# Performance work log

Measured on AMD Instinct MI355X. Metric: run time of the kernel, lower is better.

Reference implementation:

```python
import math
import jax
import jax.numpy as jnp
from jax import lax
import numpy as np

D_MODEL = 1024
BATCH = 16
SEQ = 256
DEPTH = 2
DEC_BATCH = 8
DEC_SEQ = 4096
PAST_LEN = 512

GRID_W = 64
N_EVEN = (DEPTH + 1) // 2
N_ODD = DEPTH // 2
EPS = 1e-6
NEG_INF = -1e30
QBLK = 128
ROPE_THETA = 10000.0

D_SSD = D_MODEL
SSD_HEADDIM = 64
SSD_HEADS = D_SSD // SSD_HEADDIM
SSD_GROUPS = 4
SSD_HPG = SSD_HEADS // SSD_GROUPS
SSD_STATE = 128
SSD_CHUNK = 128
D_CONV = 5
CONV_CH = D_SSD + 2 * SSD_GROUPS * SSD_STATE
D_POOL = D_MODEL
POOL_WINDOWS = (2, 4, 8, 16)
POOL_GROUP = D_POOL // len(POOL_WINDOWS)
IN_EVEN = D_SSD + CONV_CH + 2 * SSD_HEADS + 2 * D_POOL
DIFF_HEADS = 8
DIFF_HD = 64
W_DIFF = DIFF_HEADS * 2 * DIFF_HD
WIN_HEADS = 16
WIN_KV = 4
WIN_GROUP = WIN_HEADS // WIN_KV
WIN_HD = 64
WINDOW = 128
WIN_BLK = 128
W_WIN = WIN_HEADS * WIN_HD
IN_ODD = 4 * W_DIFF + 2 * W_WIN + 2 * WIN_KV * WIN_HD


def rmsnorm(x, g=None):
    xf = x.astype(jnp.float32)
    y = (xf * lax.rsqrt(jnp.mean(xf * xf, axis=-1, keepdims=True) + EPS)).astype(x.dtype)
    return y if g is None else y * g


def split_cols(u, sizes):
    offs = np.cumsum(sizes)[:-1].tolist()
    return jnp.split(u, offs, axis=-1)


def split_blocks(a, axis):
    t = a.shape[axis]
    a = a.reshape(a.shape[:axis] + (t // QBLK, QBLK) + a.shape[axis + 1:])
    return jnp.moveaxis(a, axis, 0)


def merge_blocks(a, axis):
    a = jnp.moveaxis(a, 0, axis)
    return a.reshape(a.shape[:axis] + (a.shape[axis] * a.shape[axis + 1],) + a.shape[axis + 2:])


def ada_mod(cvec, w, b):
    m = (jax.nn.silu(cvec) @ w + b)[:, None, :]
    return jnp.split(m, 3, axis=-1)


def modulated_norm(x, shift, scale):
    return rmsnorm(x) * (1 + scale) + shift


def axial_rope_tables(t_len, d):
    n_rows = t_len // GRID_W
    row = jnp.repeat(jnp.arange(n_rows), GRID_W).astype(jnp.float32)
    col = jnp.tile(jnp.arange(GRID_W), n_rows).astype(jnp.float32)
    nf = d // 4
    inv = ROPE_THETA ** (-jnp.arange(nf, dtype=jnp.float32) / nf)
    ang = jnp.stack([row[:, None] * inv, col[:, None] * inv], axis=1)
    return jnp.cos(ang), jnp.sin(ang)


def apply_axial_rope(x, cos, sin):
    nf = cos.shape[-1]
    shp = x.shape
    xr = x.reshape(shp[:-1] + (2, 2, nf))
    x1, x2 = xr[..., 0, :], xr[..., 1, :]
    c, s = cos.astype(x.dtype), sin.astype(x.dtype)
    out = jnp.stack([x1 * c - x2 * s, x2 * c + x1 * s], axis=-2)
    return out.reshape(shp)


def centred_dwconv(x, w, b):
    pad = D_CONV // 2
    y = lax.conv_general_dilated(x, w[:, None, :], window_strides=(1,), padding=[(pad, pad)],
                                 dimension_numbers=('NWC', 'WIO', 'NWC'),
                                 feature_group_count=x.shape[-1])
    return y + b


def ssd_scan(x, dt, A, Bm, Cm, h0):
    bsz, t_len = x.shape[:2]
    nc = t_len // SSD_CHUNK

    def chunk(a):
        return a.reshape((bsz, nc, SSD_CHUNK) + a.shape[2:])

    a = chunk(dt.astype(jnp.float32) * A.astype(jnp.float32))
    xdt = chunk(x * dt[..., None])
    Bc, Cc = chunk(Bm), chunk(Cm)
    a_cs = jnp.cumsum(a, axis=2)
    a_cs_t = jnp.moveaxis(a_cs, 2, -1)
    seg = a_cs_t[..., :, None] - a_cs_t[..., None, :]
    lower = jnp.tril(jnp.ones((SSD_CHUNK, SSD_CHUNK), dtype=bool))
    l_mat = jnp.exp(jnp.where(lower, seg, NEG_INF))
    cb = jnp.einsum('bclgn,bcsgn->bcgls', Cc, Bc)
    y_diag = jnp.einsum('bcgrls,bcsgrp->bclgrp', cb[:, :, :, None] * l_mat, xdt)
    decay_to_end = jnp.exp(a_cs[:, :, -1:] - a_cs)
    states = jnp.einsum('bclgn,bclgr,bclgrp->bcgrpn', Bc, decay_to_end, xdt)
    chunk_decay = jnp.exp(a_cs[:, :, -1])

    def step(h, inp):
        st, dec = inp
        return h * dec[..., None, None] + st, h

    h_final, h_prev = lax.scan(step, h0.astype(states.dtype),
                               (jnp.moveaxis(states, 1, 0), jnp.moveaxis(chunk_decay, 1, 0)))
    h_prev = jnp.moveaxis(h_prev, 0, 1)
    y_off = jnp.einsum('bclgn,bcgrpn,bclgr->bclgrp', Cc, h_prev, jnp.exp(a_cs))
    y = (y_diag + y_off).reshape(x.shape)
    return y.astype(x.dtype), h_final.astype(x.dtype)


def pool_mixer(xb, pool_w, pool_scale):
    bsz, t_len, _ = xb.shape
    ng = len(POOL_WINDOWS)
    xg = xb.reshape(bsz, t_len, ng, POOL_GROUP).astype(jnp.float32)
    cs = jnp.concatenate([jnp.zeros((bsz, 1, ng, POOL_GROUP), jnp.float32), jnp.cumsum(xg, axis=1)], axis=1)
    win = np.array(POOL_WINDOWS)
    left = win // 2
    right = win - 1 - left
    t = jnp.arange(t_len)
    lo = jnp.clip(t[None, :] - left[:, None], 0, t_len)
    hi = jnp.clip(t[None, :] + right[:, None] + 1, 0, t_len)
    gi = jnp.arange(ng)[:, None]
    s = cs[:, hi, gi] - cs[:, lo, gi]
    mean = s / (hi - lo).astype(jnp.float32)[None, :, :, None]
    pooled = (jnp.moveaxis(mean, 1, 2) - xg).astype(xb.dtype)
    y = jnp.einsum('btgc,gcd->btgd', pooled, pool_w).reshape(bsz, t_len, D_POOL)
    return y * pool_scale


def even_mixer(h, w_in, conv_w, conv_b, A_log, dt_bias, D_skip, norm_g, pool_w, pool_scale, w_out, h0_fwd, h0_bwd):
    bsz, t_len, _ = h.shape
    u = h @ w_in
    z_a, xbc, dt_raw, z_b, x_b = split_cols(u, [D_SSD, CONV_CH, 2 * SSD_HEADS, D_POOL, D_POOL])
    xbc = jax.nn.silu(centred_dwconv(xbc, conv_w, conv_b))
    xs, Bm, Cm = split_cols(xbc, [D_SSD, SSD_GROUPS * SSD_STATE, SSD_GROUPS * SSD_STATE])
    xs = xs.reshape(bsz, t_len, SSD_GROUPS, SSD_HPG, SSD_HEADDIM)
    Bm = Bm.reshape(bsz, t_len, SSD_GROUPS, SSD_STATE)
    Cm = Cm.reshape(bsz, t_len, SSD_GROUPS, SSD_STATE)
    dt = jax.nn.softplus(dt_raw.reshape(bsz, t_len, 2, SSD_GROUPS, SSD_HPG)
                         + dt_bias.reshape(2, SSD_GROUPS, SSD_HPG))
    A = -jnp.exp(A_log.reshape(2, SSD_GROUPS, SSD_HPG))

    def to_grp(s):
        return s.reshape(bsz, SSD_GROUPS, SSD_HPG, SSD_HEADDIM, SSD_STATE)

    def flip(a):
        return jnp.flip(a, axis=1)

    y_f, h_f = ssd_scan(xs, dt[:, :, 0], A[0], Bm, Cm, to_grp(h0_fwd))
    y_b, h_b = ssd_scan(flip(xs), flip(dt[:, :, 1]), A[1], flip(Bm), flip(Cm), to_grp(h0_bwd))
    y = y_f + flip(y_b) + xs * D_skip.reshape(SSD_GROUPS, SSD_HPG, 1)
    y_ssd = rmsnorm(y.reshape(bsz, t_len, D_SSD) * jax.nn.silu(z_a), norm_g)
    y_pool = pool_mixer(x_b, pool_w, pool_scale) * jax.nn.silu(z_b)
    out = jnp.concatenate([y_ssd, y_pool], axis=-1) @ w_out
    return (out,
            h_f.reshape(bsz, SSD_HEADS, SSD_HEADDIM, SSD_STATE),
            h_b.reshape(bsz, SSD_HEADS, SSD_HEADDIM, SSD_STATE))


def odd_project(h, w_in):
    bsz, t_len, _ = h.shape
    u = h @ w_in
    qc, kc, vc, zc, qd, kd, vd, zd = split_cols(
        u, [W_DIFF, W_DIFF, W_DIFF, W_DIFF, W_WIN, WIN_KV * WIN_HD, WIN_KV * WIN_HD, W_WIN])
    qc = qc.reshape(bsz, t_len, DIFF_HEADS, 2, DIFF_HD).transpose(0, 2, 3, 1, 4)
    kc = kc.reshape(bsz, t_len, DIFF_HEADS, 2, DIFF_HD).transpose(0, 2, 3, 1, 4)
    vc = vc.reshape(bsz, t_len, DIFF_HEADS, 2 * DIFF_HD).transpose(0, 2, 1, 3)
    qd = qd.reshape(bsz, t_len, WIN_KV, WIN_GROUP, WIN_HD).transpose(0, 2, 3, 1, 4)
    kd = kd.reshape(bsz, t_len, WIN_KV, WIN_HD).transpose(0, 2, 1, 3)
    vd = vd.reshape(bsz, t_len, WIN_KV, WIN_HD).transpose(0, 2, 1, 3)
    return qc, kc, vc, zc, qd, kd, vd, zd


def diff_lambda(lam_params, layer_idx):
    lam_init = 0.8 - 0.6 * math.exp(-0.3 * layer_idx)
    lq1, lk1, lq2, lk2 = lam_params[0], lam_params[1], lam_params[2], lam_params[3]
    lam = (jnp.exp(jnp.sum(lq1 * lk1).astype(jnp.float32))
           - jnp.exp(jnp.sum(lq2 * lk2).astype(jnp.float32)) + lam_init)
    return lam, lam_init


def diff_attention(q, k, v, lam):
    scale = DIFF_HD ** -0.5

    def block(qb):
        s = jnp.einsum('bhiqd,bhikd->bhiqk', qb, k).astype(jnp.float32) * scale
        p = jax.nn.softmax(s, axis=-1)
        attn = p[:, :, 0] - lam * p[:, :, 1]
        return jnp.einsum('bhqk,bhkv->bhqv', attn.astype(v.dtype), v)

    out = lax.map(block, split_blocks(q, axis=3))
    return merge_blocks(out, axis=2)


def sink_attention(q, k, v, sink):
    scale = WIN_HD ** -0.5
    sk = sink.astype(jnp.float32)[None, :, :, None, None]

    def block(qb):
        s = jnp.einsum('bkgqd,bkld->bkgql', qb, k).astype(jnp.float32) * scale
        logits = jnp.concatenate([s, jnp.broadcast_to(sk, s.shape[:-1] + (1,))], axis=-1)
        p = jax.nn.softmax(logits, axis=-1)[..., :-1]
        return jnp.einsum('bkgql,bkld->bkgqd', p.astype(v.dtype), v)

    out = lax.map(block, split_blocks(q, axis=3))
    return merge_blocks(out, axis=3)


def window_sink_attention(q, k, v, k_ctx, v_ctx, sink):
    t_len = q.shape[3]
    nb = t_len // WIN_BLK
    n_ctx = k_ctx.shape[2]
    scale = WIN_HD ** -0.5
    pad = ((0, 0), (0, 0), (WIN_BLK, WIN_BLK), (0, 0))
    k_pad = jnp.pad(k, pad)
    v_pad = jnp.pad(v, pad)
    sk = sink.astype(jnp.float32)[None, :, :, None, None]

    def block(i):
        start = i * WIN_BLK
        qb = lax.dynamic_slice_in_dim(q, start, WIN_BLK, axis=3)
        kw = lax.dynamic_slice_in_dim(k_pad, start, 3 * WIN_BLK, axis=2)
# ... rest of the reference not shown
```

## Files before the change

### kernel.hip

```cpp
#include <hip/hip_runtime.h>
#include <hip/hip_cooperative_groups.h>
#include <cstdio>
#include <cstdint>
namespace cg = cooperative_groups;

#define DI __device__ __forceinline__
#define LAS __attribute__((address_space(3)))
typedef unsigned short bf16_t;
typedef short bf16x8 __attribute__((ext_vector_type(8)));
typedef short s16x4 __attribute__((ext_vector_type(4)));
typedef float f32x2 __attribute__((ext_vector_type(2)));
typedef float f32x4 __attribute__((ext_vector_type(4)));
typedef float f32x16 __attribute__((ext_vector_type(16)));
typedef unsigned u32x2 __attribute__((ext_vector_type(2)));
typedef unsigned u32x4 __attribute__((ext_vector_type(4)));
typedef __bf16 bf16x2_t __attribute__((ext_vector_type(2)));
typedef LAS unsigned char* ldsp;

constexpr int DM = 1024;
constexpr int R_CTX = 4096, R_ALL = 36864;
constexpr int GRP_ROW0[2] = {0, 20480};
constexpr int GRP_ROWS[2] = {20480, 16384};
constexpr int MAXROWS = 20480;
constexpr int N_E = 5376;
// ... 669 lines not shown
        if (!lat) { float* o = F.out + (dir ? OUT_SSD_B : OUT_SSD_F) + (size_t)(seq * 16 + head) * 8192 + e;
            *(f32x4*)o = (f32x4){hv[0], hv[1], hv[2], hv[3]}; *(f32x4*)(o + 4) = (f32x4){hv[4], hv[5], hv[6], hv[7]}; }
    }
}

DI void phase_y(Frame& F, int grp) {
    const int row0 = GRP_ROW0[grp], rows = GRP_ROWS[grp], nch = rows >> 7;
    const bf16_t* xraw = (const bf16_t*)(F.ws + WS_XBCRAW);
    const float* dtv = (const float*)(F.ws + WS_DTV); const float* acs = (const float*)(F.ws + WS_ACS);
    const bf16_t* hprev = (const bf16_t*)(F.ws + WS_REGA);
    const bf16_t* zab = (const bf16_t*)(F.out + OUT_X + (size_t)row0 * DM);
    bf16_t* aout = (bf16_t*)(F.ws + WS_AOUT);
    const ldsp Bimg = F.lds, Cimg = F.lds + 34816, ximg = F.lds + 69632; LAS float* arr = (LAS float*)(F.lds + 143360);
    const int lane = F.lane, h = lane >> 5, r32 = lane & 31, i16 = lane & 15, qq = i16 >> 2, pp = i16 & 3, blk = (lane >> 4) & 1;
    const int lt = F.wave & 3, pt = F.wave >> 2;
    for (int unit = F.bid; unit < nch * 4; unit += F.G) {
        const int ci = unit >> 2, g = unit & 3, rbase = ci * 128;
        { const RowInfo ri = rowinfo(row0 + rbase);
#pragma unroll 1
          for (int id = F.tid; id < 1024; id += 512) { const int chunk = id & 63, rb = id >> 6;
              if (chunk < 16) conv_rows_to_lds(xraw, F.p.in[I_ECONVW], F.p.in[I_ECONVB], rbase, ri.t, ri.T, 1024 + g * 128 + chunk * 8, rb, Bimg + chunk * 16, 272);
              else if (chunk < 32) conv_rows_to_lds(xraw, F.p.in[I_ECONVW], F.p.in[I_ECONVB], rbase, ri.t, ri.T, 1536 + g * 128 + (chunk - 16) * 8, rb, Cimg + (chunk - 16) * 16, 272);
              else conv_rows_to_lds(xraw, F.p.in[I_ECONVW], F.p.in[I_ECONVB], rbase, ri.t, ri.T, g * 256 + (chunk - 32) * 8, rb, ximg + (chunk - 32) * 16, 576); } }
#pragma unroll
        for (int i = 0; i < 4; ++i) { const int v = F.tid + 512 * i, kind = v >> 9, r = (v >> 7) & 3, l = v & 127, j = (kind & 1) * 16 + g * 4 + r;
            arr[v] = (kind < 2 ? acs : dtv)[(size_t)(rbase + l) * 32 + j]; }
#pragma unroll
        for (int i = 0; i < 2; ++i) { const int v = F.tid + 512 * i, dirb = v >> 9, r = (v >> 7) & 3, sidx = v & 127, j = dirb * 16 + g * 4 + r;
            const int e = dirb ? (sidx & ~31) : (sidx | 31);
            arr[2048 + v] = __expf(acs[(size_t)(rbase + e) * 32 + j] - acs[(size_t)(rbase + sidx) * 32 + j]) * dtv[(size_t)(rbase + sidx) * 32 + j]; }
        __syncthreads();
        const int l = lt * 32 + r32;
        const ldsp cfp = Cimg + l * 272 + 8 * h * 2;
        const size_t rl = (size_t)(rbase + l);
        f32x16 cbt[4];
#pragma unroll
        for (int st = 0; st < 4; ++st) {
#pragma unroll
            for (int i = 0; i < 16; ++i) cbt[st][i] = 0.f;
            const ldsp bfp = Bimg + (st * 32 + r32) * 272 + 8 * h * 2;
#pragma unroll
            for (int ks = 0; ks < 8; ++ks) cbt[st] = MFMA32(lds_ld128(bfp + 32 * ks), lds_ld128(cfp + 32 * ks), cbt[st]);
        }
        __syncthreads();
#pragma unroll 1
        for (int r = 0; r < 4; ++r) {
            const int head = g * 4 + r;
            const bf16_t* hf = hprev + ((size_t)(ci * 32 + head) * 64 + pt * 32 + r32) * 128 + 8 * h;
            const bf16_t* hb = hf + (size_t)16 * 8192;
            bf16x8 hfv[8];
#pragma unroll
            for (int ks = 0; ks < 8; ++ks) hfv[ks] = *(const bf16x8*)(hf + 16 * ks);

            const float af_l = arr[(0 * 4 + r) * 128 + l], ab_l = arr[(1 * 4 + r) * 128 + l];
            f32x16 yd;
#pragma unroll
            for (int i = 0; i < 16; ++i) yd[i] = 0.f;
#pragma unroll
            for (int st = 0; st < 4; ++st) {
                const LAS float* as_ = arr + r * 128 + st * 32 + 4 * h;
                f32x16 gm;
                if (st < lt) {
                    const float rf = __expf(fminf(af_l - arr[(0 * 4 + r) * 128 + st * 32 + 31], 0.f));
#pragma unroll
                    for (int q = 0; q < 4; ++q) { const f32x4 cfv = *(const LAS f32x4*)(as_ + 4 * 512 + 8 * q);
#pragma unroll
                        for (int e = 0; e < 4; ++e) gm[4 * q + e] = cbt[st][4 * q + e] * (rf * cfv[e]); }
                } else if (st > lt) {
                    const float rf = __expf(fminf(ab_l - arr[(1 * 4 + r) * 128 + st * 32], 0.f));
#pragma unroll
                    for (int q = 0; q < 4; ++q) { const f32x4 cfv = *(const LAS f32x4*)(as_ + 5 * 512 + 8 * q);
#pragma unroll
                        for (int e = 0; e < 4; ++e) gm[4 * q + e] = cbt[st][4 * q + e] * (rf * cfv[e]); }
                } else {
                    int dq = r32 - 4 * h; asm volatile("" : "+v"(dq));
#pragma unroll
                    for (int i = 0; i < 16; ++i) { const int so = (i & 3) + 8 * (i >> 2);
                        const float ef = __expf(fminf(af_l - as_[so], 0.f)) * as_[2 * 512 + so];
                        const float eb = __expf(fminf(ab_l - as_[1 * 512 + so], 0.f)) * as_[3 * 512 + so];
                        gm[i] = cbt[st][i] * ((dq >= so ? ef : 0.f) + (dq <= so ? eb : 0.f)); }
                }
#pragma unroll
                for (int k2 = 0; k2 < 2; ++k2) {
                    const ldsp xa = ximg + (st * 32 + 16 * k2 + 4 * h + qq) * 576 + (r * 64 + pt * 32 + 16 * blk) * 2 + 8 * pp;
                    yd = MFMA32(cat8(lds_tr(xa), lds_tr(xa + 8 * 576)), pack8(gm, k2), yd);
                }
            }
            f32x16 tf, tb;
#pragma unroll
            for (int i = 0; i < 16; ++i) { tf[i] = 0.f; tb[i] = 0.f; }
#pragma unroll
            for (int ks = 0; ks < 8; ++ks) tf = MFMA32(hfv[ks], lds_ld128(cfp + 32 * ks), tf);
#pragma unroll
            for (int ks = 0; ks < 8; ++ks) tb = MFMA32(*(const bf16x8*)(hb + 16 * ks), lds_ld128(cfp + 32 * ks), tb);
            const float ef_l = __expf(af_l), eb_l = __expf(ab_l), Dh = F.p.in[I_ED][head];
            LAS float* ystg = (LAS float*)Bimg;
#pragma unroll
            for (int q4 = 0; q4 < 4; ++q4) {
                const int p0 = pt * 32 + 8 * q4 + 4 * h;
                const u32x2 xv = *(const LAS u32x2*)(ximg + l * 576 + (r * 64 + p0) * 2);
                f32x4 yv;
                yv[0] = yd[4 * q4 + 0] + tf[4 * q4 + 0] * ef_l + tb[4 * q4 + 0] * eb_l + Dh * lo_f(xv.x);
                yv[1] = yd[4 * q4 + 1] + tf[4 * q4 + 1] * ef_l + tb[4 * q4 + 1] * eb_l + Dh * hi_f(xv.x);
                yv[2] = yd[4 * q4 + 2] + tf[4 * q4 + 2] * ef_l + tb[4 * q4 + 2] * eb_l + Dh * lo_f(xv.y);
                yv[3] = yd[4 * q4 + 3] + tf[4 * q4 + 3] * ef_l + tb[4 * q4 + 3] * eb_l + Dh * hi_f(xv.y);
                *(LAS f32x4*)(ystg + l * 68 + p0) = yv;
            }
            __syncthreads();
            {
                const int row = F.tid >> 2, c16 = (F.tid & 3) * 16; const size_t rg = (size_t)(rbase + row);
                const u32x4 z0 = *(const u32x4*)(zab + rg * 2048 + head * 64 + c16), z1 = *(const u32x4*)(zab + rg * 2048 + head * 64 + c16 + 8);
                const unsigned zz[8] = {z0.x, z0.y, z0.z, z0.w, z1.x, z1.y, z1.z, z1.w};
                float ss = 0.f; unsigned ow[8];
#pragma unroll
                for (int q = 0; q < 4; ++q) { const f32x4 yv = *(const LAS f32x4*)(ystg + row * 68 + c16 + 4 * q); const f32x4 gn = *(const f32x4*)(F.p.in[I_ENORMG] + head * 64 + c16 + 4 * q);
                    const float v0 = yv[0] * silu_f(lo_f(zz[2 * q])), v1 = yv[1] * silu_f(hi_f(zz[2 * q])), v2 = yv[2] * silu_f(lo_f(zz[2 * q + 1])), v3 = yv[3] * silu_f(hi_f(zz[2 * q + 1]));
                    ss += (v0 * v0 + v1 * v1) + (v2 * v2 + v3 * v3);
                    ow[2 * q] = pk2(v0 * gn.x, v1 * gn.y); ow[2 * q + 1] = pk2(v2 * gn.z, v3 * gn.w); }
                *(u32x4*)(aout + rg * 2048 + head * 64 + c16) = (u32x4){ow[0], ow[1], ow[2], ow[3]}; *(u32x4*)(aout + rg * 2048 + head * 64 + c16 + 8) = (u32x4){ow[4], ow[5], ow[6], ow[7]};
                ss += shfl_idx(ss, F.lane ^ 1); ss += shfl_idx(ss, F.lane ^ 2);
                if ((F.tid & 3) == 0 && !F.probe) atomicAdd((float*)(F.ws + WS_SSY) + rg, ss);
            }
            __syncthreads();
        }
        __syncthreads();
    }
}
DI void phase_cachecopy(Frame& F) {
    const bf16_t* u1 = (const bf16_t*)(F.ws + WS_U);
    const int gt = F.bid * NTHREADS + F.tid, NT = F.G * NTHREADS;
    for (int it = gt; it < R_CTX * 320; it += NT) {
        const int row = it / 320, ch = it - row * 320, b = row >> 8, t = row & 255;
        int col; float* o;
        if (ch < 128) { col = 1024 + ch * 8; o = F.out + OUT_DIFF_K + ((size_t)(b * 8 + (ch >> 4)) * 256 + t) * 128 + (ch & 15) * 8; }
        else if (ch < 256) { const int c2 = ch - 128; col = 2048 + c2 * 8; o = F.out + OUT_DIFF_V + ((size_t)(b * 8 + (c2 >> 4)) * 256 + t) * 128 + (c2 & 15) * 8; }
        else if (ch < 288) { const int c2 = ch - 256; col = 5120 + c2 * 8; o = F.out + OUT_WIN_K + ((size_t)(b * 4 + (c2 >> 3)) * 256 + t) * 64 + (c2 & 7) * 8; }
        else { const int c2 = ch - 288; col = 5376 + c2 * 8; o = F.out + OUT_WIN_V + ((size_t)(b * 4 + (c2 >> 3)) * 256 + t) * 64 + (c2 & 7) * 8; }
        const u32x4 v = *(const u32x4*)(u1 + (size_t)row * N_O + col);
        *(f32x4*)o = (f32x4){lo_f(v.x), hi_f(v.x), lo_f(v.y), hi_f(v.y)}; *(f32x4*)(o + 4) = (f32x4){lo_f(v.z), hi_f(v.z), lo_f(v.w), hi_f(v.w)};
    }
}

struct AttnSeg { unsigned k, v; int ldk, ldv, nt; };
struct AttnEpi { unsigned aout, z; float lam, oml; };

#ifndef ATT_LEAD
#define ATT_LEAD(w) ((w) < 4)
#endif
#ifndef ATT_PRIO
#define ATT_PRIO 0
#endif
constexpr float ATT_THR = 8.f;
#ifndef ATT_ROT
#define ATT_ROT(qb) (9 * ((qb) & 7))
#endif
#ifndef ATT_VD
#define ATT_VD 1
#endif
DI void glds16(const void* gsrc, unsigned lds_dst) { unsigned keep;
    asm volatile("s_mov_b32 %0, m0\n\ts_mov_b32 m0, %2\n\ts_nop 0\n\tglobal_load_lds_dwordx4 %1, off\n\ts_mov_b32 m0, %0" : "=&s"(keep) : "v"(gsrc), "s"(lds_dst) : "memory"); }
template <int DV, bool WIN> DI void attn_epilogue(Frame& F, f32x16 (&O)[DV / 32], float lsum, float m, float sink_l2, const AttnEpi E);
template <int DV, int KSLOTS, bool WIN, int PM = 0, bool QPRE = false>
DI void attn_unit(Frame& F, const unsigned qoff, const AttnSeg s0, const AttnSeg s1, int qpos0, int kpos1, bool maskwin, float sink_l2, const AttnEpi E, const int rot, u32x4 (&qpre)[4], const unsigned qnext, const bool more) {
    constexpr int KIMG = 8192, KSTAGE = KSLOTS * KIMG, VROW = DV * 2, VSTAGE = 64 * VROW, VBASE = 3 * KSTAGE, QBASE = VBASE + 4 * VSTAGE, NDV = DV / 32;
    constexpr int VD = ATT_VD;
    constexpr int VP = VSTAGE / 8192, OPS = KSLOTS + VP;
    int lane; asm volatile("v_mbcnt_lo_u32_b32 %0, -1, 0\n\tv_mbcnt_hi_u32_b32 %0, -1, %0" : "=v"(lane));
    const int wave = F.wave, slot = wave & 1, qb = wave >> 1;
    const int h = lane >> 5, r32 = lane & 31, i16 = lane & 15, qq = i16 >> 2, pp = i16 & 3, blk = (lane >> 4) & 1;
    const int NT = s0.nt + s1.nt;
    const unsigned lds0 = (unsigned)(uintptr_t)F.lds;
#define ATT_QF(d0) lds_ld128(qimg + (d0) * 32)
    const int dk_row = 8 * wave + (lane >> 3), dk_col = (((lane & 7) ^ ((dk_row >> 1) & 7)) * 8);
    const int dv_row = DV == 128 ? 4 * wave + (lane >> 4) : 8 * wave + (lane >> 3);
    const int dv_col = DV == 128 ? (((((lane & 15) >> 2) ^ (dv_row & 3)) * 32) + (lane & 3) * 8) : (((((lane & 7) >> 2) ^ ((dv_row >> 1) & 1)) * 32) + (lane & 3) * 8);
#define ATT_DMA(tt0, ks_, vs_) do { int tr_ = (tt0) + rot; tr_ = tr_ >= NT ? tr_ - NT : tr_; const bool in0 = tr_ < s0.nt; const int ldk_ = in0 ? s0.ldk : s1.ldk, ldv_ = in0 ? s0.ldv : s1.ldv; const int tl = in0 ? tr_ : tr_ - s0.nt; \
        const char* kb_ = (const char*)F.ws + (in0 ? s0.k : s1.k) + (size_t)tl * 128 * ldk_; const char* vb_ = (const char*)F.ws + (in0 ? s0.v : s1.v) + (size_t)tl * 128 * ldv_; \
        const unsigned ko_ = (unsigned)(dk_row * ldk_ + dk_col) * 2u; \
        _Pragma("unroll") for (int s_ = 0; s_ < KSLOTS; ++s_) glds16(kb_ + ko_ + s_ * 128, (unsigned)__builtin_amdgcn_readfirstlane((int)(lds0 + (ks_) * KSTAGE + s_ * KIMG + wave * 1024))); \
        const unsigned vo_ = (unsigned)(dv_row * ldv_ + dv_col) * 2u; \
        _Pragma("unroll") for (int j_ = 0; j_ < VP; ++j_) glds16(vb_ + (size_t)j_ * 64 * ldv_ + vo_, (unsigned)__builtin_amdgcn_readfirstlane((int)(lds0 + VBASE + (vs_) * VSTAGE + (wave + 8 * j_) * 1024))); } while (0)
#define ATT_VMWAIT(n) do { if ((n) == 4) asm volatile("s_waitcnt vmcnt(4)" ::: "memory"); else if ((n) == 2) asm volatile("s_waitcnt vmcnt(2)" ::: "memory"); else asm volatile("s_waitcnt vmcnt(0)" ::: "memory"); } while (0)
    int kro[4];
#pragma unroll
    for (int d0 = 0; d0 < 4; ++d0) kro[d0] = r32 * 128 + ((((2 * d0 + h) ^ ((r32 >> 1) & 7))) << 4);
    int vro[NDV];
#pragma unroll
    for (int d = 0; d < NDV; ++d) vro[d] = (4 * h + qq) * VROW + ((d ^ (DV == 128 ? qq : (qq >> 1))) * 64) + blk * 32 + pp * 8;
#define ATT_QK(P0, P1, ks_) do { const ldsp kimg_ = F.lds + (ks_) * KSTAGE + (KSLOTS == 2 ? slot * KIMG : 0); bf16x8 kf_[8]; \
        _Pragma("unroll") for (int d0 = 0; d0 < 4; ++d0) { kf_[2 * d0] = lds_ld128(kimg_ + kro[d0]); kf_[2 * d0 + 1] = lds_ld128(kimg_ + kro[d0] + 4096); } \
        __builtin_amdgcn_sched_barrier(0); \
        bf16x8 qf_[4]; _Pragma("unroll") for (int d0 = 0; d0 < 4; ++d0) qf_[d0] = ATT_QF(d0); \
        P0 = MFMA32(kf_[0], qf_[0], negm); P1 = MFMA32(kf_[1], qf_[0], negm); \
        _Pragma("unroll") for (int d0 = 1; d0 < 4; ++d0) { P0 = MFMA32(kf_[2 * d0], qf_[d0], P0); P1 = MFMA32(kf_[2 * d0 + 1], qf_[d0], P1); } \
        __builtin_amdgcn_sched_barrier(0); } while (0)
    ATT_DMA(0, 0, 0); ATT_DMA(1, 1, 1); ATT_DMA(2, 2, 2);
    const ldsp qimg = F.lds + QBASE + wave * (32 * 144) + r32 * 144 + h * 16;
    { const bf16_t* qp = (const bf16_t*)(F.ws + qoff) + (size_t)(qb * 32 + r32) * N_O + slot * 64 + 8 * h;
#pragma unroll
      for (int d0 = 0; d0 < 4; ++d0) { const u32x4 v = QPRE ? qpre[d0] : *(const u32x4*)(qp + 16 * d0); u32x4 o;
          o.x = pk2(lo_f(v.x) * C2, hi_f(v.x) * C2); o.y = pk2(lo_f(v.y) * C2, hi_f(v.y) * C2); o.z = pk2(lo_f(v.z) * C2, hi_f(v.z) * C2); o.w = pk2(lo_f(v.w) * C2, hi_f(v.w) * C2);
          lds_st128(qimg + d0 * 32, o); } }
    ATT_VMWAIT(OPS);
    bar_lds();
    f32x16 O[NDV];
#pragma unroll
    for (int d = 0; d < NDV; ++d)
#pragma unroll
        for (int i = 0; i < 16; ++i) O[d][i] = 0.f;
    float m = 0.f, lsum = 0.f;
    f32x16 negm;
#pragma unroll
    for (int i = 0; i < 16; ++i) negm[i] = 0.f;
    const int qpos = qpos0 + qb * 32 + r32;
    f32x16 pC0, pC1;
    ATT_QK(pC0, pC1, 0);
    {
        float rm = fmaxf(pC0[0], pC1[0]);
#pragma unroll
        for (int i = 1; i < 16; ++i) asm("v_max3_f32 %0, %0, %1, %2" : "+v"(rm) : "v"(pC0[i]), "v"(pC1[i]));
        { auto rr = __builtin_amdgcn_permlane32_swap(__float_as_uint(rm), __float_as_uint(rm), false, false); rm = fmaxf(__uint_as_float(rr[0]), __uint_as_float(rr[1])); }
        m = rm;
#pragma unroll
        for (int i = 0; i < 16; ++i) { pC0[i] = __builtin_amdgcn_exp2f(pC0[i] - rm); pC1[i] = __builtin_amdgcn_exp2f(pC1[i] - rm); negm[i] = -rm; }
    }
    bar_lds();
    bf16x8 qv[4];
#pragma unroll
    for (int d0 = 0; d0 < 4; ++d0) qv[d0] = ATT_QF(d0);
    int ks1 = 1, ks3 = 0, vs0 = 0, vs3 = 3;
    for (int tt = 0; tt < NT; ++tt) {
        f32x16 pN0, pN1;
        u32x4 w[4];
        {
            const ldsp kimg_ = F.lds + ks1 * KSTAGE + (KSLOTS == 2 ? slot * KIMG : 0);
#define ATT_KF(j) lds_ld128(kimg_ + kro[(j) >> 1] + ((j) & 1) * 4096)
            bf16x8 kf[8];
            kf[0] = ATT_KF(0); kf[1] = ATT_KF(1); kf[2] = ATT_KF(2);
            if (PM < 5 && tt + 3 < NT) ATT_DMA(tt + 3, ks3, vs3);
            asm volatile("" : "+v"(pC0), "+v"(pC1));
            __builtin_amdgcn_sched_barrier(0);
            float ps = 0.f;
#pragma unroll
            for (int j = 0; j < 8; ++j) {
                if (j + 3 < 8) kf[j + 3] = ATT_KF(j + 3);
                if (j & 1) pN1 = MFMA32(kf[j], qv[j >> 1], j < 2 ? negm : pN1); else pN0 = MFMA32(kf[j], qv[j >> 1], j < 2 ? negm : pN0);
                if (PM < 4) { ps += (pC0[2 * j] + pC0[2 * j + 1]) + (pC1[2 * j] + pC1[2 * j + 1]);
                w[j >> 2][j & 3] = pk2(pC0[2 * j], pC0[2 * j + 1]); w[2 + (j >> 2)][j & 3] = pk2(pC1[2 * j], pC1[2 * j + 1]); }
                else if (j == 0) { w[0] = __builtin_bit_cast(u32x4, (f32x4){pC0[0], pC0[1], pC0[2], pC0[3]}); w[1] = __builtin_bit_cast(u32x4, (f32x4){pC0[4], pC0[5], pC0[6], pC0[7]}); w[2] = __builtin_bit_cast(u32x4, (f32x4){pC1[0], pC1[1], pC1[2], pC1[3]}); w[3] = __builtin_bit_cast(u32x4, (f32x4){pC1[4], pC1[5], pC1[6], pC1[7]}); }
            }
#pragma unroll
            for (int j = 0; j < 8; ++j) { __builtin_amdgcn_sched_group_barrier(0x008, 1, 0); __builtin_amdgcn_sched_group_barrier(0x100, 1, 0); if (PM < 4) __builtin_amdgcn_sched_group_barrier(0x002, 6, 0); }
            asm volatile("" : "+v"(ps), "+v"(w[0]), "+v"(w[1]), "+v"(w[2]), "+v"(w[3]));
            __builtin_amdgcn_sched_barrier(0);
            lsum += ps;
#undef ATT_KF
        }
        const ldsp vb = F.lds + VBASE + vs0 * VSTAGE;
        bf16x8 vf[4][NDV];
#define ATT_VF(k4_, d_) (PM == 1 ? lds_ld128(vb + ((d_) * 32 + r32) * 128 + (((2 * (k4_) + h) ^ ((r32 >> 1) & 7)) << 4)) : cat8(lds_tr(vb + vro[d_] + (k4_) * 16 * VROW), lds_tr(vb + vro[d_] + (k4_) * 16 * VROW + 8 * VROW)))
#pragma unroll
        for (int k4 = 0; k4 < VD; ++k4)
#pragma unroll
            for (int d = 0; d < NDV; ++d) vf[k4][d] = ATT_VF(k4, d);
        bf16x8 pk[4];
        pk[0] = __builtin_bit_cast(bf16x8, w[0]); pk[1] = __builtin_bit_cast(bf16x8, w[1]); pk[2] = __builtin_bit_cast(bf16x8, w[2]); pk[3] = __builtin_bit_cast(bf16x8, w[3]);
        float fsc = 1.f; bool resc = false;
        if (PM < 4 && tt + 1 < NT) {
            if (WIN && maskwin && tt + 1 >= s0.nt) {
                const int kb = kpos1 + (tt + 1 - s0.nt) * 64;
#pragma unroll
                for (int i = 0; i < 16; ++i) { const int kp = kb + crow(i, h); int d = qpos - kp; d = d < 0 ? -d : d; if (d > 128) pN0[i] = -INFINITY; int d2 = qpos - kp - 32; d2 = d2 < 0 ? -d2 : d2; if (d2 > 128) pN1[i] = -INFINITY; }
            }
            float rm = fmaxf(pN0[0], pN1[0]), rm1, rm2, rm3;
            asm volatile("v_max_f32 %0, %1, %2" : "=v"(rm1) : "v"(pN0[1]), "v"(pN1[1]));
            asm volatile("v_max_f32 %0, %1, %2" : "=v"(rm2) : "v"(pN0[2]), "v"(pN1[2]));
            asm volatile("v_max_f32 %0, %1, %2" : "=v"(rm3) : "v"(pN0[3]), "v"(pN1[3]));
#pragma unroll
            for (int i = 4; i < 16; i += 4) {
                asm volatile("v_max3_f32 %0, %0, %1, %2" : "+v"(rm) : "v"(pN0[i]), "v"(pN1[i])); asm volatile("v_max3_f32 %0, %0, %1, %2" : "+v"(rm1) : "v"(pN0[i + 1]), "v"(pN1[i + 1]));
                asm volatile("v_max3_f32 %0, %0, %1, %2" : "+v"(rm2) : "v"(pN0[i + 2]), "v"(pN1[i + 2])); asm volatile("v_max3_f32 %0, %0, %1, %2" : "+v"(rm3) : "v"(pN0[i + 3]), "v"(pN1[i + 3])); }
            asm volatile("v_max_f32 %0, %0, %1" : "+v"(rm2) : "v"(rm3));
            asm volatile("v_max3_f32 %0, %0, %1, %2" : "+v"(rm) : "v"(rm1), "v"(rm2));
            { auto rr = __builtin_amdgcn_permlane32_swap(__float_as_uint(rm), __float_as_uint(rm), false, false); rm = fmaxf(__uint_as_float(rr[0]), __uint_as_float(rr[1])); }
            const float delta = rm > ATT_THR ? rm : 0.f;
            if (__any(delta != 0.f)) {
                resc = true; m += delta; fsc = __builtin_amdgcn_exp2f(-delta);
#pragma unroll
                for (int i = 0; i < 16; ++i) { pN0[i] -= delta; pN1[i] -= delta; negm[i] = -m; }
            }
        }
        {
            asm volatile("" : "+v"(pN0), "+v"(pN1));
            __builtin_amdgcn_sched_barrier(0);
            constexpr int EPG = 32 / (NDV * 4);
#pragma unroll
            for (int k4 = 0; k4 < 4; ++k4) {
#pragma unroll
                for (int d = 0; d < NDV; ++d) {
                    if (k4 + VD < 4) vf[k4 + VD][d] = ATT_VF(k4 + VD, d);
                    O[d] = MFMA32(vf[k4][d], pk[k4], O[d]);
#pragma unroll
                    for (int e = 0; e < EPG; ++e) { const int idx = (k4 * NDV + d) * EPG + e;
                        if (PM >= 4) continue; if (idx < 16) pN0[idx] = __builtin_amdgcn_exp2f(pN0[idx]); else pN1[idx - 16] = __builtin_amdgcn_exp2f(pN1[idx - 16]); }
                }
            }
#pragma unroll
            for (int g = 0; g < NDV * 4; ++g) { __builtin_amdgcn_sched_group_barrier(0x008, 1, 0); if (g < NDV * (4 - VD)) __builtin_amdgcn_sched_group_barrier(0x100, PM == 1 ? 1 : 2, 0); if (PM < 4) __builtin_amdgcn_sched_group_barrier(0x400, EPG, 0); }
            asm volatile("" : "+v"(pN0), "+v"(pN1));
            __builtin_amdgcn_sched_barrier(0);
        }
        if (resc) {
            lsum *= fsc;
#pragma unroll
            for (int d = 0; d < NDV; ++d)
#pragma unroll
                for (int i = 0; i < 16; ++i) O[d][i] *= fsc;
        }
        pC0 = pN0; pC1 = pN1;
        ks1 = ks1 == 2 ? 0 : ks1 + 1; ks3 = ks3 == 2 ? 0 : ks3 + 1; vs0 = (vs0 + 1) & 3; vs3 = (vs3 + 1) & 3;
        if (PM < 5 && tt + 3 < NT) ATT_VMWAIT(OPS); else ATT_VMWAIT(0);
        if (PM != 6) bar_lds();
    }
#undef ATT_DMA
#undef ATT_VMWAIT
#undef ATT_QK
#undef ATT_VF
#undef ATT_QF
    if (QPRE && more) { const bf16_t* qn = (const bf16_t*)(F.ws + qnext) + (size_t)(qb * 32 + r32) * N_O + slot * 64 + 8 * h;
#pragma unroll
        for (int d0 = 0; d0 < 4; ++d0) qpre[d0] = *(const u32x4*)(qn + 16 * d0); }
    attn_epilogue<DV, WIN>(F, O, lsum, m, sink_l2, E);
}
template <int DV, bool WIN>
DI void attn_epilogue(Frame& F, f32x16 (&O)[DV / 32], float lsum, float m, float sink_l2, const AttnEpi E) {
    constexpr int NDV = DV / 32;
    int lane; asm volatile("v_mbcnt_lo_u32_b32 %0, -1, 0\n\tv_mbcnt_hi_u32_b32 %0, -1, %0" : "=v"(lane));
    const int wave = F.wave, tid = wave * 64 + lane, slot = wave & 1, qb = wave >> 1, h = lane >> 5, r32 = lane & 31;
    { auto rr = __builtin_amdgcn_permlane32_swap(__float_as_uint(lsum), __float_as_uint(lsum), false, false); lsum = __uint_as_float(rr[0]) + __uint_as_float(rr[1]); }
    if (WIN) lsum += __builtin_amdgcn_exp2f(sink_l2 - m);
    const float inv = 1.f / lsum;
    u32x4 zpre[4];
#pragma unroll
    for (int k = 0; k < 4; ++k) { const int it = tid + 512 * k, q = it >> 4, cc = it & 15; zpre[k] = *(const u32x4*)((const bf16_t*)(F.ws + E.z) + (size_t)q * N_O + cc * 8); }
    LAS float* Y = (LAS float*)F.lds;
    if (!WIN) {
        LAS float* X = (LAS float*)(F.lds + 67584) + qb * 4096;
        if (slot == 1) {
            const float sc = inv * E.lam;
#pragma unroll
            for (int d = 0; d < NDV; ++d)
#pragma unroll
                for (int i = 0; i < 16; ++i) X[(d * 32 + crow(i, h)) * 32 + r32] = O[d][i] * sc;
        }
        bar_lds();
        if (slot == 0) {
            float ss = 0.f;
#pragma unroll
            for (int d = 0; d < NDV; ++d)
#pragma unroll
                for (int i = 0; i < 16; ++i) { const float v = O[d][i] * inv - X[(d * 32 + crow(i, h)) * 32 + r32]; O[d][i] = v; ss += v * v; }
            { auto rr = __builtin_amdgcn_permlane32_swap(__float_as_uint(ss), __float_as_uint(ss), false, false); ss = __uint_as_float(rr[0]) + __uint_as_float(rr[1]); }
            const float rstd = rsqrtf(ss * (1.f / 128.f) + EPS) * E.oml;
#pragma unroll
            for (int d = 0; d < NDV; ++d)
#pragma unroll
                for (int q4 = 0; q4 < 4; ++q4)
                    *(LAS f32x4*)(Y + (qb * 32 + r32) * 132 + d * 32 + 8 * q4 + 4 * h) = (f32x4){O[d][4 * q4] * rstd, O[d][4 * q4 + 1] * rstd, O[d][4 * q4 + 2] * rstd, O[d][4 * q4 + 3] * rstd};
        }
        bar_lds();
    } else {
#pragma unroll
        for (int d = 0; d < NDV; ++d)
#pragma unroll
            for (int q4 = 0; q4 < 4; ++q4)
                *(LAS f32x4*)(Y + (qb * 32 + r32) * 132 + slot * 64 + d * 32 + 8 * q4 + 4 * h) = (f32x4){O[d][4 * q4] * inv, O[d][4 * q4 + 1] * inv, O[d][4 * q4 + 2] * inv, O[d][4 * q4 + 3] * inv};
        bar_lds();
    }
#pragma unroll
    for (int k = 0; k < 4; ++k) {
        const int it = tid + 512 * k, q = it >> 4, cc = it & 15;
        const f32x4 y0 = *(const LAS f32x4*)(Y + q * 132 + cc * 8), y1 = *(const LAS f32x4*)(Y + q * 132 + cc * 8 + 4);
        f32x4 g0 = {1.f, 1.f, 1.f, 1.f}, g1 = g0;
        if (!WIN) { g0 = *(const f32x4*)(F.p.in[I_OSUBG] + cc * 8); g1 = *(const f32x4*)(F.p.in[I_OSUBG] + cc * 8 + 4); }
        const u32x4 z = zpre[k];
        u32x4 o; o.x = pk2(y0.x * g0.x * silu_f(lo_f(z.x)), y0.y * g0.y * silu_f(hi_f(z.x))); o.y = pk2(y0.z * g0.z * silu_f(lo_f(z.y)), y0.w * g0.w * silu_f(hi_f(z.y)));
        o.z = pk2(y1.x * g1.x * silu_f(lo_f(z.z)), y1.y * g1.y * silu_f(hi_f(z.z))); o.w = pk2(y1.z * g1.z * silu_f(lo_f(z.w)), y1.w * g1.w * silu_f(hi_f(z.w)));
        *(u32x4*)((bf16_t*)(F.ws + E.aout) + (size_t)q * 2048 + cc * 8) = o;
    }
    bar_lds();
}

template <int PM = 0, int ONLY = 0>
DI void phase_attn(Frame& F, int grp) {
    const float lam = ((const float*)(F.ws + WS_LAM))[0], oml = ((const float*)(F.ws + WS_LAM))[1];
    const unsigned lat0 = grp == 0 ? R_CTX : 0;
    constexpr unsigned UB = (unsigned)WS_U, AB = (unsigned)WS_AOUT;
    const int NU = 1024 + (grp == 0 ? 256 : 0);
    u32x4 qpre[4];
    const size_t qlane = (size_t)((F.wave >> 1) * 32 + (F.lane & 31)) * N_O + (F.wave & 1) * 64 + 8 * (F.lane >> 5);
    if (ONLY == 0 || ONLY == 1) {
    auto qoff_c = [&](int u) { if (u < 1024) { const int x = u & 7, qb = (u >> 3) & 31, bh = (u >> 8) * 8 + x, bl = bh >> 3, hh = bh & 7; return UB + ((lat0 + bl * 4096 + qb * 128) * N_O + hh * 128) * 2; }
                               const int c = u - 1024, b = c >> 4, hh = (c >> 1) & 7, qb = c & 1; return UB + ((unsigned)(b * 256 + qb * 128) * N_O + hh * 128) * 2; };
    if (F.bid < NU) { const bf16_t* qn = (const bf16_t*)(F.ws + qoff_c(F.bid)) + qlane;
#pragma unroll
        for (int d0 = 0; d0 < 4; ++d0) qpre[d0] = *(const u32x4*)(qn + 16 * d0); }
    for (int u = F.bid; u < NU; u += F.G) {
        AttnSeg s0, s1; AttnEpi E; unsigned q0; int rot;
        if (u < 1024) {
            const int x = u & 7, qb = (u >> 3) & 31, bh = (u >> 8) * 8 + x, bl = bh >> 3, hh = bh & 7, b = grp * 4 + bl;
            const unsigned ls = lat0 + bl * 4096; q0 = qb * 128;
            s0 = AttnSeg{(unsigned)WS_CK + (unsigned)(b * 8 + hh) * 512 * 128 * 2, (unsigned)WS_CV + (unsigned)(b * 8 + hh) * 512 * 128 * 2, 128, 128, 8};
            s1 = AttnSeg{UB + (ls * N_O + 1024 + hh * 128) * 2, UB + (ls * N_O + 2048 + hh * 128) * 2, N_O, N_O, 64};
            E = AttnEpi{AB + ((ls + q0) * 2048 + hh * 128) * 2, UB + ((ls + q0) * N_O + 3072 + hh * 128) * 2, lam, oml};
            rot = ATT_ROT(qb);
        } else {
            const int c = u - 1024, b = c >> 4, hh = (c >> 1) & 7, qb = c & 1; const unsigned ls = b * 256; q0 = qb * 128;
            s0 = AttnSeg{UB, UB, N_O, N_O, 0};
            s1 = AttnSeg{UB + (ls * N_O + 1024 + hh * 128) * 2, UB + (ls * N_O + 2048 + hh * 128) * 2, N_O, N_O, 4};
            E = AttnEpi{AB + ((ls + q0) * 2048 + hh * 128) * 2, UB + ((ls + q0) * N_O + 3072 + hh * 128) * 2, lam, oml};
            rot = 0;
        }
        const bool more = u + F.G < NU;
        attn_unit<128, 2, false, PM, true>(F, qoff_c(u), s0, s1, (int)q0, 0, false, 0.f, E, rot, qpre, more ? qoff_c(u + F.G) : 0u, more);
    } }
    if (ONLY == 0 || ONLY == 2) {
    auto qoff_w = [&](int u) { if (u < 1024) { const int x = u & 7, qb = (u >> 3) & 31, combo = (u >> 8) * 8 + x, bl = combo >> 3, kv = (combo >> 1) & 3, gp = combo & 1; return UB + ((lat0 + bl * 4096 + qb * 128) * N_O + 4096 + (kv * 4 + 2 * gp) * 64) * 2; }
                               const int c = u - 1024, b = c >> 4, kv = (c >> 2) & 3, gp = (c >> 1) & 1, qb = c & 1; return UB + ((unsigned)(b * 256 + qb * 128) * N_O + 4096 + (kv * 4 + 2 * gp) * 64) * 2; };
    if (F.bid < NU) { const bf16_t* qn = (const bf16_t*)(F.ws + qoff_w(F.bid)) + qlane;
#pragma unroll
        for (int d0 = 0; d0 < 4; ++d0) qpre[d0] = *(const u32x4*)(qn + 16 * d0); }
    for (int u = F.bid; u < NU; u += F.G) {
        AttnSeg s0, s1; AttnEpi E; int q0, ks, hd0; bool mw;
        if (u < 1024) {
            const int x = u & 7, qb = (u >> 3) & 31, combo = (u >> 8) * 8 + x, bl = combo >> 3, kv = (combo >> 1) & 3, gp = combo & 1, b = grp * 4 + bl;
            const unsigned ls = lat0 + bl * 4096; q0 = qb * 128; hd0 = kv * 4 + 2 * gp;
            ks = max(0, q0 - 128); const int ke = min(4096, q0 + 256);
            s0 = AttnSeg{(unsigned)WS_WK + (unsigned)(b * 4 + kv) * 512 * 64 * 2, (unsigned)WS_WV + (unsigned)(b * 4 + kv) * 512 * 64 * 2, 64, 64, 8};
            s1 = AttnSeg{UB + ((ls + ks) * N_O + 5120 + kv * 64) * 2, UB + ((ls + ks) * N_O + 5376 + kv * 64) * 2, N_O, N_O, (ke - ks) >> 6};
            E = AttnEpi{AB + ((ls + q0) * 2048 + 1024 + hd0 * 64) * 2, UB + ((ls + q0) * N_O + 5632 + hd0 * 64) * 2, 0.f, 0.f};
            mw = true;
        } else {
            const int c = u - 1024, b = c >> 4, kv = (c >> 2) & 3, gp = (c >> 1) & 1, qb = c & 1; const unsigned ls = b * 256; q0 = qb * 128; hd0 = kv * 4 + 2 * gp; ks = 0;
            s0 = AttnSeg{UB, UB, N_O, N_O, 0};
            s1 = AttnSeg{UB + (ls * N_O + 5120 + kv * 64) * 2, UB + (ls * N_O + 5376 + kv * 64) * 2, N_O, N_O, 4};
            E = AttnEpi{AB + ((ls + q0) * 2048 + 1024 + hd0 * 64) * 2, UB + ((ls + q0) * N_O + 5632 + hd0 * 64) * 2, 0.f, 0.f};
            mw = false;
        }
        const float sk = F.p.in[I_OSINK][hd0 + (F.wave & 1)] * LOG2E;
        const bool more = u + F.G < NU;
        attn_unit<64, 1, true, 0, true>(F, qoff_w(u), s0, s1, q0, ks, mw, sk, E, 0, qpre, more ? qoff_w(u + F.G) : 0u, more);
    } }
}

DI void phase_final(Frame& F, int grp) {
    const int row0 = GRP_ROW0[grp], rows = GRP_ROWS[grp];
    const int gw = F.bid * NWAVES + F.wave, NGW = F.G * NWAVES;
    const float* ng = F.p.in[I_FNORMG];
    const bf16_t* x2b = (const bf16_t*)(F.ws + WS_REGA);
    for (int rl = gw; rl < rows; rl += 2 * NGW) {
        f32x4 v[2][4]; float s[2];
#pragma unroll
        for (int q = 0; q < 2; ++q) { const u32x2* xr = (const u32x2*)(x2b + (size_t)min(rl + q * NGW, rows - 1) * DM) + F.lane;
#pragma unroll
            for (int j = 0; j < 4; ++j) { const u32x2 w = xr[64 * j]; v[q][j] = (f32x4){lo_f(w.x), hi_f(w.x), lo_f(w.y), hi_f(w.y)}; } }
#pragma unroll
        for (int q = 0; q < 2; ++q) { float t = 0.f;
#pragma unroll
            for (int j = 0; j < 4; ++j) t += (v[q][j].x * v[q][j].x + v[q][j].y * v[q][j].y) + (v[q][j].z * v[q][j].z + v[q][j].w * v[q][j].w);
            s[q] = t; }
#pragma unroll
        for (int o = 1; o < 64; o <<= 1) { s[0] += shfl_idx(s[0], F.lane ^ o); s[1] += shfl_idx(s[1], F.lane ^ o); }
#pragma unroll
        for (int q = 0; q < 2; ++q) { if (rl + q * NGW >= rows) continue;
            const float rstd = rsqrtf(s[q] * (1.f / DM) + EPS);
            f32x4* xr = (f32x4*)(F.out + OUT_X + (size_t)(row0 + rl + q * NGW) * DM) + F.lane;
#pragma unroll
            for (int j = 0; j < 4; ++j) { const f32x4 g = *((const f32x4*)ng + F.lane + 64 * j); xr[64 * j] = v[q][j] * rstd * g; } }
    }
}
#define RLX_AGENT __ATOMIC_RELAXED, __HIP_MEMORY_SCOPE_AGENT
// ... 172 lines not shown
```

Before: 3.360 ms.

## Deepen attention K/V prefetch ring to four tiles and keep Q in registers

The attention unit's K/V LDS ring becomes parameterised by a lookahead LA, default 4, instead of a fixed 3-deep ring, and vmcnt waits are relaxed so more tile DMAs stay in flight. Q fragments are now kept in registers instead of staged through an LDS image, which frees LDS for the larger rings. The tile rotation formula also changes. The aim is to hide global-to-LDS latency better, at the cost of more LDS and VGPR pressure, and the new PM==7 halving of NT is a risky semantic change.

```diff
diff --git a/kernel.hip b/kernel.hip
--- a/kernel.hip
+++ b/kernel.hip
@@ -845,7 +845,10 @@
 #endif
 constexpr float ATT_THR = 8.f;
 #ifndef ATT_ROT
-#define ATT_ROT(qb) (9 * ((qb) & 7))
+#define ATT_ROT(qb) ((2 * (qb)) % 72)
+#endif
+#ifndef ATT_LA
+#define ATT_LA 4
 #endif
 #ifndef ATT_VD
 #define ATT_VD 1
@@ -855,15 +858,16 @@
 template <int DV, bool WIN> DI void attn_epilogue(Frame& F, f32x16 (&O)[DV / 32], float lsum, float m, float sink_l2, const AttnEpi E);
 template <int DV, int KSLOTS, bool WIN, int PM = 0, bool QPRE = false>
 DI void attn_unit(Frame& F, const unsigned qoff, const AttnSeg s0, const AttnSeg s1, int qpos0, int kpos1, bool maskwin, float sink_l2, const AttnEpi E, const int rot, u32x4 (&qpre)[4], const unsigned qnext, const bool more) {
-    constexpr int KIMG = 8192, KSTAGE = KSLOTS * KIMG, VROW = DV * 2, VSTAGE = 64 * VROW, VBASE = 3 * KSTAGE, QBASE = VBASE + 4 * VSTAGE, NDV = DV / 32;
+    constexpr int LA = ATT_LA, KR = LA, VR = LA + 1;
+    constexpr int KIMG = 8192, KSTAGE = KSLOTS * KIMG, VROW = DV * 2, VSTAGE = 64 * VROW, VBASE = KR * KSTAGE, NDV = DV / 32;
+    static_assert(VBASE + VR * VSTAGE <= LDS_BYTES - 8192, "attention rings exceed LDS");
     constexpr int VD = ATT_VD;
     constexpr int VP = VSTAGE / 8192, OPS = KSLOTS + VP;
     int lane; asm volatile("v_mbcnt_lo_u32_b32 %0, -1, 0\n\tv_mbcnt_hi_u32_b32 %0, -1, %0" : "=v"(lane));
     const int wave = F.wave, slot = wave & 1, qb = wave >> 1;
     const int h = lane >> 5, r32 = lane & 31, i16 = lane & 15, qq = i16 >> 2, pp = i16 & 3, blk = (lane >> 4) & 1;
-    const int NT = s0.nt + s1.nt;
+    const int NT = PM == 7 ? (s0.nt + s1.nt) / 2 : s0.nt + s1.nt;
     const unsigned lds0 = (unsigned)(uintptr_t)F.lds;
-#define ATT_QF(d0) lds_ld128(qimg + (d0) * 32)
     const int dk_row = 8 * wave + (lane >> 3), dk_col = (((lane & 7) ^ ((dk_row >> 1) & 7)) * 8);
     const int dv_row = DV == 128 ? 4 * wave + (lane >> 4) : 8 * wave + (lane >> 3);
     const int dv_col = DV == 128 ? (((((lane & 15) >> 2) ^ (dv_row & 3)) * 32) + (lane & 3) * 8) : (((((lane & 7) >> 2) ^ ((dv_row >> 1) & 1)) * 32) + (lane & 3) * 8);
@@ -873,7 +877,7 @@
         _Pragma("unroll") for (int s_ = 0; s_ < KSLOTS; ++s_) glds16(kb_ + ko_ + s_ * 128, (unsigned)__builtin_amdgcn_readfirstlane((int)(lds0 + (ks_) * KSTAGE + s_ * KIMG + wave * 1024))); \
         const unsigned vo_ = (unsigned)(dv_row * ldv_ + dv_col) * 2u; \
         _Pragma("unroll") for (int j_ = 0; j_ < VP; ++j_) glds16(vb_ + (size_t)j_ * 64 * ldv_ + vo_, (unsigned)__builtin_amdgcn_readfirstlane((int)(lds0 + VBASE + (vs_) * VSTAGE + (wave + 8 * j_) * 1024))); } while (0)
-#define ATT_VMWAIT(n) do { if ((n) == 4) asm volatile("s_waitcnt vmcnt(4)" ::: "memory"); else if ((n) == 2) asm volatile("s_waitcnt vmcnt(2)" ::: "memory"); else asm volatile("s_waitcnt vmcnt(0)" ::: "memory"); } while (0)
+#define ATT_VMWAIT(n) do { if ((n) == 8) asm volatile("s_waitcnt vmcnt(8)" ::: "memory"); else if ((n) == 6) asm volatile("s_waitcnt vmcnt(6)" ::: "memory"); else if ((n) == 4) asm volatile("s_waitcnt vmcnt(4)" ::: "memory"); else if ((n) == 3) asm volatile("s_waitcnt vmcnt(3)" ::: "memory"); else if ((n) == 2) asm volatile("s_waitcnt vmcnt(2)" ::: "memory"); else if ((n) == 1) asm volatile("s_waitcnt vmcnt(1)" ::: "memory"); else { static_assert(true, ""); asm volatile("s_waitcnt vmcnt(0)" ::: "memory"); } } while (0)
     int kro[4];
 #pragma unroll
     for (int d0 = 0; d0 < 4; ++d0) kro[d0] = r32 * 128 + ((((2 * d0 + h) ^ ((r32 >> 1) & 7))) << 4);
@@ -883,18 +887,18 @@
 #define ATT_QK(P0, P1, ks_) do { const ldsp kimg_ = F.lds + (ks_) * KSTAGE + (KSLOTS == 2 ? slot * KIMG : 0); bf16x8 kf_[8]; \
         _Pragma("unroll") for (int d0 = 0; d0 < 4; ++d0) { kf_[2 * d0] = lds_ld128(kimg_ + kro[d0]); kf_[2 * d0 + 1] = lds_ld128(kimg_ + kro[d0] + 4096); } \
         __builtin_amdgcn_sched_barrier(0); \
-        bf16x8 qf_[4]; _Pragma("unroll") for (int d0 = 0; d0 < 4; ++d0) qf_[d0] = ATT_QF(d0); \
-        P0 = MFMA32(kf_[0], qf_[0], negm); P1 = MFMA32(kf_[1], qf_[0], negm); \
-        _Pragma("unroll") for (int d0 = 1; d0 < 4; ++d0) { P0 = MFMA32(kf_[2 * d0], qf_[d0], P0); P1 = MFMA32(kf_[2 * d0 + 1], qf_[d0], P1); } \
+        P0 = MFMA32(kf_[0], qv[0], negm); P1 = MFMA32(kf_[1], qv[0], negm); \
+        _Pragma("unroll") for (int d0 = 1; d0 < 4; ++d0) { P0 = MFMA32(kf_[2 * d0], qv[d0], P0); P1 = MFMA32(kf_[2 * d0 + 1], qv[d0], P1); } \
         __builtin_amdgcn_sched_barrier(0); } while (0)
-    ATT_DMA(0, 0, 0); ATT_DMA(1, 1, 1); ATT_DMA(2, 2, 2);
-    const ldsp qimg = F.lds + QBASE + wave * (32 * 144) + r32 * 144 + h * 16;
+#pragma unroll
+    for (int t = 0; t < LA; ++t) ATT_DMA(t, t, t);
+    bf16x8 qv[4];
     { const bf16_t* qp = (const bf16_t*)(F.ws + qoff) + (size_t)(qb * 32 + r32) * N_O + slot * 64 + 8 * h;
 #pragma unroll
       for (int d0 = 0; d0 < 4; ++d0) { const u32x4 v = QPRE ? qpre[d0] : *(const u32x4*)(qp + 16 * d0); u32x4 o;
           o.x = pk2(lo_f(v.x) * C2, hi_f(v.x) * C2); o.y = pk2(lo_f(v.y) * C2, hi_f(v.y) * C2); o.z = pk2(lo_f(v.z) * C2, hi_f(v.z) * C2); o.w = pk2(lo_f(v.w) * C2, hi_f(v.w) * C2);
-          lds_st128(qimg + d0 * 32, o); } }
-    ATT_VMWAIT(OPS);
+          qv[d0] = __builtin_bit_cast(bf16x8, o); } }
+    ATT_VMWAIT((LA - 2) * OPS);
     bar_lds();
     f32x16 O[NDV];
 #pragma unroll
@@ -918,10 +922,7 @@
         for (int i = 0; i < 16; ++i) { pC0[i] = __builtin_amdgcn_exp2f(pC0[i] - rm); pC1[i] = __builtin_amdgcn_exp2f(pC1[i] - rm); negm[i] = -rm; }
     }
     bar_lds();
-    bf16x8 qv[4];
-#pragma unroll
-    for (int d0 = 0; d0 < 4; ++d0) qv[d0] = ATT_QF(d0);
-    int ks1 = 1, ks3 = 0, vs0 = 0, vs3 = 3;
+    int ks1 = 1 % KR, ksI = 0, vs0 = 0, vsI = LA % VR;
     for (int tt = 0; tt < NT; ++tt) {
         f32x16 pN0, pN1;
         u32x4 w[4];
@@ -930,7 +931,7 @@
 #define ATT_KF(j) lds_ld128(kimg_ + kro[(j) >> 1] + ((j) & 1) * 4096)
             bf16x8 kf[8];
             kf[0] = ATT_KF(0); kf[1] = ATT_KF(1); kf[2] = ATT_KF(2);
-            if (PM < 5 && tt + 3 < NT) ATT_DMA(tt + 3, ks3, vs3);
+            if (PM < 5 && tt + LA < NT) ATT_DMA(tt + LA, ksI, vsI);
             asm volatile("" : "+v"(pC0), "+v"(pC1));
             __builtin_amdgcn_sched_barrier(0);
             float ps = 0.f;
@@ -1011,15 +1012,14 @@
                 for (int i = 0; i < 16; ++i) O[d][i] *= fsc;
         }
         pC0 = pN0; pC1 = pN1;
-        ks1 = ks1 == 2 ? 0 : ks1 + 1; ks3 = ks3 == 2 ? 0 : ks3 + 1; vs0 = (vs0 + 1) & 3; vs3 = (vs3 + 1) & 3;
-        if (PM < 5 && tt + 3 < NT) ATT_VMWAIT(OPS); else ATT_VMWAIT(0);
+        ks1 = ks1 == KR - 1 ? 0 : ks1 + 1; ksI = ksI == KR - 1 ? 0 : ksI + 1; vs0 = vs0 == VR - 1 ? 0 : vs0 + 1; vsI = vsI == VR - 1 ? 0 : vsI + 1;
+        if (PM >= 5) ATT_VMWAIT(0); else if (LA == 4 && tt + 4 < NT) ATT_VMWAIT(2 * OPS); else if (tt + 3 < NT) ATT_VMWAIT(OPS); else ATT_VMWAIT(0);
         if (PM != 6) bar_lds();
     }
 #undef ATT_DMA
 #undef ATT_VMWAIT
 #undef ATT_QK
 #undef ATT_VF
-#undef ATT_QF
     if (QPRE && more) { const bf16_t* qn = (const bf16_t*)(F.ws + qnext) + (size_t)(qb * 32 + r32) * N_O + slot * 64 + 8 * h;
 #pragma unroll
         for (int d0 = 0; d0 < 4; ++d0) qpre[d0] = *(const u32x4*)(qn + 16 * d0); }
```

Measured after the change: 3.383 ms (median of 2 runs). About the same (+0.7%).
